# Optimization experiments

Hardware: AMD Instinct MI355X
Metric: run time of the kernel (lower is better)

The kernel has to match this reference:

```python
import jax, jax.numpy as jnp
from jax import lax

D_MODEL = 1024
BATCH = 4
SEQ = 4096
DEPTH = 4

CHUNK = 64
N_MIXERS = 2
FOX_HEADS = 16
FOX_HEAD_DIM = D_MODEL // FOX_HEADS
FOX_Q_BLOCK = 128
FOX_IN = 3 * D_MODEL + FOX_HEADS
GLA_HEADS = 4
GLA_KEY_DIM = D_MODEL // 2
GLA_VAL_DIM = D_MODEL
GLA_DK = GLA_KEY_DIM // GLA_HEADS
GLA_DV = GLA_VAL_DIM // GLA_HEADS
GLA_GATE_RANK = 16
GLA_GATE_TAU = 16.0
GLA_IN = 2 * GLA_KEY_DIM + GLA_VAL_DIM + GLA_GATE_RANK + GLA_VAL_DIM
D_FF = 4 * D_MODEL
EPS = 1e-6
N_FOX_LAYERS = (DEPTH + 1) // 2
N_GLA_LAYERS = DEPTH // 2


def rms_norm(x, g):
    xf = x.astype(jnp.float32)
    y = xf * lax.rsqrt(jnp.mean(xf * xf, axis=-1, keepdims=True) + EPS)
    return (y * g.astype(jnp.float32)).astype(x.dtype)


def fox_mixer(h, w_in, b_f, w_out):
    B, S, _ = h.shape
    H, HD, QB = FOX_HEADS, FOX_HEAD_DIM, FOX_Q_BLOCK
    proj = h @ w_in
    q, k, v, f_logit = jnp.split(proj, [D_MODEL, 2 * D_MODEL, 3 * D_MODEL], axis=-1)
    q = q.reshape(B, S, H, HD)
    k = k.reshape(B, S, H, HD)
    v = v.reshape(B, S, H, HD)
    log_f = jax.nn.log_sigmoid((f_logit + b_f).astype(jnp.float32))
    c = jnp.cumsum(log_f, axis=1).transpose(0, 2, 1)
    nqb = S // QB
    q_blocks = q.reshape(B, nqb, QB, H, HD).transpose(1, 0, 3, 2, 4)
    cq_blocks = c.reshape(B, H, nqb, QB).transpose(2, 0, 1, 3)
    t_blocks = jnp.arange(S).reshape(nqb, QB)
    k_pos = jnp.arange(S)
    scale = HD ** -0.5

    def block(args):
        qb, cqb, tb = args
        logits = jnp.einsum('bhqd,bshd->bhqs', qb, k).astype(jnp.float32) * scale
        logits = logits + cqb[..., :, None] - c[:, :, None, :]
        mask = k_pos[None, :] <= tb[:, None]
        logits = jnp.where(mask, logits, -jnp.inf)
        p = jax.nn.softmax(logits, axis=-1)
        return jnp.einsum('bhqs,bshd->bqhd', p.astype(v.dtype), v)

    o = lax.map(block, (q_blocks, cq_blocks, t_blocks))
    o = o.transpose(1, 0, 2, 3, 4).reshape(B, S, D_MODEL)
    return o @ w_out


def gla_mixer(h, w_in, w_gate_up, b_gate, g_norm, w_out):
    B, S, _ = h.shape
    H, DK, DV, C = GLA_HEADS, GLA_DK, GLA_DV, CHUNK
    n = S // C
    proj = h @ w_in
    splits = [GLA_KEY_DIM, 2 * GLA_KEY_DIM, 2 * GLA_KEY_DIM + GLA_VAL_DIM,
              2 * GLA_KEY_DIM + GLA_VAL_DIM + GLA_GATE_RANK]
    q, k, v, z_lr, r = jnp.split(proj, splits, axis=-1)
    g = jax.nn.log_sigmoid((z_lr @ w_gate_up + b_gate).astype(jnp.float32)) / GLA_GATE_TAU

    def to_chunks(t, d):
        return t.astype(jnp.float32).reshape(B, n, C, H, d).transpose(1, 0, 3, 2, 4)

    qc = to_chunks(q, DK) * (DK ** -0.5)
    kc = to_chunks(k, DK)
    vc = to_chunks(v, DV)
    bc = jnp.cumsum(to_chunks(g, DK), axis=3)
    causal = jnp.tril(jnp.ones((C, C), dtype=bool))

    def step(state, inp):
        qj, kj, vj, bj = inp
        diff = bj[:, :, :, None, :] - bj[:, :, None, :, :]
        decay = jnp.exp(jnp.where(causal[:, :, None], diff, -jnp.inf))
        attn = jnp.einsum('bhtk,bhsk,bhtsk->bhts', qj, kj, decay)
        o = jnp.einsum('bhts,bhsv->bhtv', attn, vj) + \
            jnp.einsum('bhtk,bhkv->bhtv', qj * jnp.exp(bj), state)
        b_last = bj[:, :, -1, :]
        k_dec = kj * jnp.exp(b_last[:, :, None, :] - bj)
        state = state * jnp.exp(b_last)[..., None] + jnp.einsum('bhsk,bhsv->bhkv', k_dec, vj)
        return state, o

    state0 = jnp.zeros((B, H, DK, DV), jnp.float32)
    _, o = lax.scan(step, state0, (qc, kc, vc, bc))
    o = o.transpose(1, 0, 3, 2, 4).reshape(B, S, H, DV)
    o = o * lax.rsqrt(jnp.mean(o * o, axis=-1, keepdims=True) + EPS) * g_norm.astype(jnp.float32)
    o = o * jax.nn.silu(r.astype(jnp.float32)).reshape(B, S, H, DV)
    return o.reshape(B, S, D_MODEL).astype(h.dtype) @ w_out


def sqrelu_mlp(h, w_up, w_down):
    return jnp.square(jax.nn.relu(h @ w_up)) @ w_down


def setup_inputs(seed: int = 0) -> dict:
    key = jax.random.key(seed)
    ks = jax.random.split(key, 14)
    D = D_MODEL
    nrm = jax.random.normal
    x = nrm(ks[0], (BATCH, SEQ, D), jnp.float32)
    fox_w_in = nrm(ks[1], (N_FOX_LAYERS, D, FOX_IN), jnp.float32) * D ** -0.5
    fox_b_f = jax.random.uniform(ks[2], (N_FOX_LAYERS, FOX_HEADS), jnp.float32, 0.0, 3.0)
    fox_w_out = nrm(ks[3], (N_FOX_LAYERS, D, D), jnp.float32) * D ** -0.5
    gla_w_in = nrm(ks[4], (N_GLA_LAYERS, D, GLA_IN), jnp.float32) * D ** -0.5
    gla_w_gate_up = nrm(ks[5], (N_GLA_LAYERS, GLA_GATE_RANK, GLA_KEY_DIM), jnp.float32) * GLA_GATE_RANK ** -0.5
    gla_b_gate = 0.1 * nrm(ks[6], (N_GLA_LAYERS, GLA_KEY_DIM), jnp.float32)
    gla_norm_g = 1.0 + 0.05 * nrm(ks[7], (N_GLA_LAYERS, GLA_DV), jnp.float32)
    gla_w_out = nrm(ks[8], (N_GLA_LAYERS, GLA_VAL_DIM, D), jnp.float32) * GLA_VAL_DIM ** -0.5
    mlp_w_up = nrm(ks[9], (DEPTH, D, D_FF), jnp.float32) * D ** -0.5
    mlp_w_down = nrm(ks[10], (DEPTH, D_FF, D), jnp.float32) * D_FF ** -0.5
    norm_mix_g = 1.0 + 0.05 * nrm(ks[11], (DEPTH, D), jnp.float32)
    norm_mlp_g = 1.0 + 0.05 * nrm(ks[12], (DEPTH, D), jnp.float32)
    norm_final_g = 1.0 + 0.05 * nrm(ks[13], (D,), jnp.float32)
    return {'x': x, 'fox_w_in': fox_w_in, 'fox_b_f': fox_b_f, 'fox_w_out': fox_w_out,
            'gla_w_in': gla_w_in, 'gla_w_gate_up': gla_w_gate_up, 'gla_b_gate': gla_b_gate,
            'gla_norm_g': gla_norm_g, 'gla_w_out': gla_w_out,
            'mlp_w_up': mlp_w_up, 'mlp_w_down': mlp_w_down,
            'norm_mix_g': norm_mix_g, 'norm_mlp_g': norm_mlp_g, 'norm_final_g': norm_final_g}


def reference(x, fox_w_in, fox_b_f, fox_w_out, gla_w_in, gla_w_gate_up, gla_b_gate,
              gla_norm_g, gla_w_out, mlp_w_up, mlp_w_down, norm_mix_g, norm_mlp_g,
              norm_final_g):
    h = x
    for i in range(DEPTH):
        j = i // N_MIXERS
        hn = rms_norm(h, norm_mix_g[i])
        if i % N_MIXERS == 0:
            h = h + fox_mixer(hn, fox_w_in[j], fox_b_f[j], fox_w_out[j])
        else:
            h = h + gla_mixer(hn, gla_w_in[j], gla_w_gate_up[j], gla_b_gate[j],
                              gla_norm_g[j], gla_w_out[j])
        h = h + sqrelu_mlp(rms_norm(h, norm_mlp_g[i]), mlp_w_up[i], mlp_w_down[i])
    return rms_norm(h, norm_final_g)
```

## Files before the change

### kernel.hip

```cpp
#include <hip/hip_cooperative_groups.h>
#include <hip/hip_runtime.h>
#include <cstdio>
#include <cstdint>
namespace pg8 {
#define PG8_LAS __attribute__((address_space(3)))
typedef unsigned short bf16_t;
typedef short bf16x8 __attribute__((ext_vector_type(8)));
typedef float f32x4 __attribute__((ext_vector_type(4)));
typedef unsigned u32x4 __attribute__((ext_vector_type(4)));
constexpr int BM = 256, BK = 64, HALF = 128, HTB = HALF * BK * 2  , STAGE_BYTES = 8 * HTB, NXCD = 8, WGM = 8;

__host__ __device__ __forceinline__ int lds_byte(int r, int c) { const int st = (r >> 4) * 2 + (c >> 5), rr = r & 15, cc = c & 31, ob = rr * 64 + cc * 2; return st * 1024 + (ob ^ (((ob >> 9) & 1) << 5)); }
__host__ __device__ __forceinline__ void stage_rc(int b, int& R, int& C) { const int st = b / 1024, sb = b % 1024, swz = sb ^ (((sb >> 9) & 1) << 5); R = (st >> 1) * 16 + swz / 64; C = (st & 1) * 32 + (swz % 64) / 2; }
__host__ __device__ __forceinline__ int perm32(int rho) { const int n = rho >> 4, i = rho & 15; return 8 * (i >> 2) + 4 * n + (i & 3); }

struct Unit { int pm, pn; };
struct Gemm { const bf16_t* A; const bf16_t* Bt; int M, N, K; };

struct StaticOrder {
    int nM, nN, nwg, G, c;
    __host__ __device__ void init(int M, int N, int G_, int c_) { nM = M / BM; nN = N / BM; nwg = nM * nN; G = G_; c = c_; }
    __host__ __device__ bool next(int i, Unit& u) const {
        const long L = (long)i * G + c; if (L >= nwg) return false;
        int wgid = (int)L; { const int q = nwg / NXCD, r = nwg % NXCD, xcd = wgid % NXCD, off = wgid / NXCD; wgid = (xcd < r ? xcd * (q + 1) : r * (q + 1) + (xcd - r) * q) + off; }
// ... 346 lines not shown
    l_reg+=sacc; \
    if(GK){DMA_K((t)+3,sl_cur);} if(GV){DMA_V((t)+1,sl_next);} \
    CMASK(C0,C1,t); \
    { float a=MX3(C0[0],C0[1],C1[0]),b=MX3(C0[2],C0[3],C1[1]); a=MX3(a,C1[2],C1[3]); \
      _Pragma("unroll") for(int r=4;r<16;r+=4){a=MX3(a,C0[r],C0[r+1]);b=MX3(b,C0[r+2],C0[r+3]);a=MX3(a,C1[r],C1[r+1]);b=MX3(b,C1[r+2],C1[r+3]);} \
      float rm=__builtin_fmaxf(a,b); { auto rr=__builtin_amdgcn_permlane32_swap(__float_as_uint(rm),__float_as_uint(rm),false,false); rm=__builtin_fmaxf(__uint_as_float(rr[0]),__uint_as_float(rr[1])); } \
      resc=false; \
      if(__builtin_expect(__any(rm>(float)THRL),0)){ const float dl=__builtin_fmaxf(rm,0.f); mhat+=dl; nm-=dl; \
        _Pragma("unroll") for(int r=0;r<16;++r){C0[r]-=dl;C1[r]-=dl;} \
        const float f=__builtin_amdgcn_exp2f(-dl); l_reg*=f; if(hi==0)wsf[r32]=f; resc=true; } } \
    SBAR(); \
    GAPB(o[0]=__builtin_amdgcn_mfma_f32_32x32x16_bf16(PAF(0),VFR(0),o[0],0,0,0), C0,0); \
    GAPB(o[1]=__builtin_amdgcn_mfma_f32_32x32x16_bf16(PAF(0),VFR(4),o[1],0,0,0), C0,4); \
    KRD(GL,0); GAPB(o[0]=__builtin_amdgcn_mfma_f32_32x32x16_bf16(PAF(1),VFR(1),o[0],0,0,0), C0,8); \
    KRD(GL,1); GAPB(o[1]=__builtin_amdgcn_mfma_f32_32x32x16_bf16(PAF(1),VFR(5),o[1],0,0,0), C0,12); \
    KRD(GL,2); GAPB(o[0]=__builtin_amdgcn_mfma_f32_32x32x16_bf16(PAF(2),VFR(2),o[0],0,0,0), C1,0); \
    KRD(GL,3); GAPB(o[1]=__builtin_amdgcn_mfma_f32_32x32x16_bf16(PAF(2),VFR(6),o[1],0,0,0), C1,4); \
    GAPB(o[0]=__builtin_amdgcn_mfma_f32_32x32x16_bf16(PAF(3),VFR(3),o[0],0,0,0), C1,8); \
    GAPB(o[1]=__builtin_amdgcn_mfma_f32_32x32x16_bf16(PAF(3),VFR(7),o[1],0,0,0), C1,12); \
    }while(0)
  int t=1;
  #undef CMASK
  #define CMASK(P0,P1,t) do{}while(0)
  for(;t+5<NT;t+=2){
    STEP(pB0,pB1,pA0,pA1,t,true,true,true);     WAIT_BAR(2); RESC(); ROT();
    STEP(pA0,pA1,pB0,pB1,t+1,true,true,true);   WAIT_BAR(2); RESC(); ROT();
  }
  #undef CMASK
  #define CMASK(P0,P1,t) do{int jb_=(t)-(NT-4); if(jb_>=0)cmask(P0,P1,jb_,qrel,hi);}while(0)
  #define ENDW(tt) do{ if((tt)+3<NT){WAIT_BAR(2);} else if((tt)+2<NT){WAIT_BAR(1);} else {WAIT_BAR(0);} }while(0)
  for(;t+1<NT;t+=2){
    STEP(pB0,pB1,pA0,pA1,t,(t+3<NT),(t+1<NT),(t+1<NT));       ENDW(t);   RESC(); ROT();
    STEP(pA0,pA1,pB0,pB1,t+1,(t+4<NT),(t+2<NT),(t+2<NT));     ENDW(t+1); RESC(); ROT();
  }
  STEP(pB0,pB1,pA0,pA1,NT-1,false,false,false); RESC();
  { float sacc=pB0[0]+pB0[1]; _Pragma("unroll") for(int r=2;r<16;++r)sacc+=pB0[r]; _Pragma("unroll") for(int r=0;r<16;++r)sacc+=pB1[r]; l_reg+=sacc;
    pw0=(u32x4){PKW(pB0,0),PKW(pB0,2),PKW(pB0,4),PKW(pB0,6)};pw1=(u32x4){PKW(pB0,8),PKW(pB0,10),PKW(pB0,12),PKW(pB0,14)};pw2=(u32x4){PKW(pB1,0),PKW(pB1,2),PKW(pB1,4),PKW(pB1,6)};pw3=(u32x4){PKW(pB1,8),PKW(pB1,10),PKW(pB1,12),PKW(pB1,14)};
    SBAR(); pv(o,vb0+sl_cur,PAF(0),PAF(1),PAF(2),PAF(3)); }
  #undef PKW
  #undef PAF
  #undef VFR
  #undef PIN
  #undef MX3
  #undef GAPA
  #undef GAPB
  #undef EX
  #undef VRD
  #undef KRD
  #undef STEP
  #undef ENDW
  {auto rr=__builtin_amdgcn_permlane32_swap(__float_as_uint(l_reg),__float_as_uint(l_reg),false,false);l_reg=__uint_as_float(rr[0])+__uint_as_float(rr[1]);}
  if(hi==0)wsf[32+r32]=l_reg;asm volatile("s_waitcnt lgkmcnt(0)":::"memory");
  float rli[16];
  #pragma unroll
  for(int r=0;r<16;++r)rli[r]=__builtin_amdgcn_rcpf(wsf[32+crow(r,hi)]);
  bf16*Ow=O+(rowbase+q0+wid*QBLK)*DM+h*D;
  { bf16*stg=(bf16*)(shm+LDS_OST)+wid*2048;
    #pragma unroll
    for(int r=0;r<16;++r){const int orow=crow(r,hi);
      #pragma unroll
      for(int d0=0;d0<2;++d0)stg[orow*64+d0*32+r32]=__float2bfloat16(o[d0][r]*rli[r]);}
    asm volatile("s_waitcnt lgkmcnt(0)":::"memory");
    #pragma unroll
    for(int i=0;i<4;++i){const int row=i*8+(lane>>3),ch=lane&7; const u32x4 v=*(const u32x4*)(stg+row*64+ch*8); ATTN_STORE16(Ow+(long)row*DM+ch*8,v);} }
  asm volatile("s_waitcnt lgkmcnt(0)\n\ts_barrier":::"memory");
  #undef DMA_K
  #undef DMA_V
  #undef CMASK
  #undef START
  #undef RESC
  #undef ROT
}
constexpr int ATTN_LDS_BYTES=LDS_BYTES;
struct AttnTensors { const bf16* Q; const bf16* K; const bf16* V; bf16* O; };
struct AttnUnit { int bh; int qb; };
#undef BIASINIT
#undef SBAR
#undef WAIT_BAR
}
namespace cg = cooperative_groups;
constexpr int NWAVES = 8;
constexpr int BATCH = 4, SEQ = 4096, D = 1024, M = BATCH * SEQ, FF = 4096, DEPTH = 4, NIN = 3072, WIN_LD = 3088;
constexpr int N_PHASES = 26;
#ifndef MK_ONE_LAUNCH
#define MK_ONE_LAUNCH 1
#endif
constexpr size_t MiB = 1u << 20;
constexpr size_t WS_SSQ = 0;
constexpr size_t WS_SMALL = 1 * MiB;
constexpr size_t WS_EB = 2 * MiB;
constexpr size_t WS_W = 4 * MiB, W_STRIDE = 25 * MiB;
constexpr size_t W_IN = 0, W_SM = 6 * MiB, W_O = 7 * MiB, W_UP = 9 * MiB, W_DN = 17 * MiB;
constexpr size_t WS_HB = 54 * MiB;
constexpr size_t WS_Q = 86 * MiB, WS_K = 118 * MiB, WS_V = 150 * MiB, WS_LS = 182 * MiB;
constexpr size_t WS_U = 86 * MiB;
constexpr size_t WS_END = 246 * MiB;
constexpr int LDS_BYTES = 147456;
constexpr int CKL_OFF = 86016;
static_assert(attn_body::ATTN_LDS_BYTES <= CKL_OFF && CKL_OFF + 16384 <= 131072, "LDS map");

#define LAS __attribute__((address_space(3)))
typedef unsigned short bf16;
typedef unsigned v4u __attribute__((ext_vector_type(4)));
typedef unsigned v2u __attribute__((ext_vector_type(2)));
typedef float f32x4 __attribute__((ext_vector_type(4)));
typedef short bf16x8 __attribute__((ext_vector_type(8)));
#define LDS_WAIT() asm volatile("s_waitcnt lgkmcnt(0)" ::: "memory")
__device__ __forceinline__ unsigned pk2(float lo, float hi) { return pg8::cvt_pk_bf16(lo, hi); }
__device__ __forceinline__ float bf2f(unsigned short v) { return __uint_as_float((unsigned)v << 16); }
__device__ __forceinline__ float bflo(unsigned w) { return __uint_as_float(w << 16); }
__device__ __forceinline__ float bfhi(unsigned w) { return __uint_as_float(w & 0xffff0000u); }
__device__ __forceinline__ float log_sigmoid(float x) { return __builtin_fminf(x, 0.f) - log1pf(__expf(-__builtin_fabsf(x))); }
__device__ __forceinline__ float wave_sum(float v) {
#pragma unroll
    for (int o = 1; o < 64; o <<= 1) v += __shfl_xor(v, o);
    return v;
}

struct Args { const float* in[14]; float* out; unsigned char* ws; int ph_lo, ph_hi; };

__device__ __forceinline__ void transpose_item(const float* W, int ldw, int src_col0, const float* gain, bf16* WT, int K, int dst_row0, int nblk, LAS float* scr, int item, int lane) {
    const int kb = item / nblk, nb = item % nblk, k0 = 64 * kb, n0 = 32 * nb;
#pragma unroll 8
    for (int i = 0; i < 32; ++i) { const int kk = 2 * i + (lane >> 5); float w = W[(size_t)(k0 + kk) * ldw + src_col0 + n0 + (lane & 31)]; if (gain) w *= gain[k0 + kk]; scr[kk * 33 + (lane & 31)] = w; }
    LDS_WAIT(); asm volatile("" ::: "memory");
    const int c = lane & 7;
#pragma unroll
    for (int j = 0; j < 4; ++j) { const int n = (lane >> 3) + 8 * j; const LAS float* s = scr + (8 * c) * 33 + n;
        v4u o; o.x = pk2(s[0 * 33], s[1 * 33]); o.y = pk2(s[2 * 33], s[3 * 33]); o.z = pk2(s[4 * 33], s[5 * 33]); o.w = pk2(s[6 * 33], s[7 * 33]);
        *(v4u*)(WT + (size_t)(dst_row0 + n0 + n) * K + k0 + 8 * c) = o; }
    LDS_WAIT(); asm volatile("" ::: "memory");
}

__device__ __forceinline__ void convert_layer_weights(const Args& a, int L, LAS unsigned char* lds, int gw, int NGW, int wave, int lane) {
    LAS float* scr = (LAS float*)(lds + wave * 16384);
    unsigned char* wb = a.ws + WS_W + (size_t)(L & 1) * W_STRIDE;
    const int j = L >> 1; const bool fox = (L & 1) == 0;
    const float* Win = (fox ? a.in[1] : a.in[4]) + (size_t)j * D * WIN_LD;
    const float* Wo = (fox ? a.in[3] : a.in[8]) + (size_t)j * D * D;
    const float* Wup = a.in[9] + (size_t)L * D * FF; const float* Wdn = a.in[10] + (size_t)L * FF * D;
    const float* gmix = a.in[11] + L * D; const float* gmlp = a.in[12] + L * D;
    const int colB = fox ? 2048 : 2064, colS = fox ? 3072 : 2048;
    constexpr int I_A = 16 * 64, I_B = 16 * 32, I_O = 16 * 32, I_U = 16 * 128, I_D = 64 * 32, NITEMS = I_A + I_B + I_O + I_U + I_D;
    for (int it = gw; it < NITEMS; it += NGW) {
        int r = it;
        if (r < I_A) { transpose_item(Win, WIN_LD, 0, gmix, (bf16*)(wb + W_IN), D, 0, 64, scr, r, lane); continue; } r -= I_A;
        if (r < I_B) { transpose_item(Win, WIN_LD, colB, gmix, (bf16*)(wb + W_IN), D, 2048, 32, scr, r, lane); continue; } r -= I_B;
        if (r < I_O) { transpose_item(Wo, D, 0, nullptr, (bf16*)(wb + W_O), D, 0, 32, scr, r, lane); continue; } r -= I_O;
        if (r < I_U) { transpose_item(Wup, FF, 0, gmlp, (bf16*)(wb + W_UP), D, 0, 128, scr, r, lane); continue; } r -= I_U;
        transpose_item(Wdn, D, 0, nullptr, (bf16*)(wb + W_DN), FF, 0, 32, scr, r, lane);
    }
    bf16* wsm = (bf16*)(wb + W_SM);
    for (int e = gw * 64 + lane; e < 16 * D; e += NGW * 64) { const int k = e >> 4, n = e & 15; wsm[n * D + k] = (bf16)(pk2(Win[(size_t)k * WIN_LD + colS + n] * gmix[k], 0.f) & 0xffffu); }
}

namespace gla {
constexpr int H = 4, DK = 128, DV = 256, C = 64, NCH = SEQ / C;
constexpr int VT_LD = 72, KT_LD = 72, QT_LD = 136;
__device__ __forceinline__ f32x4 mfma16(bf16x8 a, bf16x8 b, f32x4 c) { return __builtin_amdgcn_mfma_f32_16x16x32_bf16(a, b, c, 0, 0, 0); }
__device__ __forceinline__ void stage_vT(const bf16* vsrc, LAS bf16* VT, int tid) {
#pragma unroll
    for (int c = 0; c < 4; ++c) { const int idx = tid + 512 * c, t = idx >> 5, d8 = idx & 31; const v4u w = *(const v4u*)(vsrc + (size_t)t * 1024 + d8 * 8);
        LAS bf16* p = VT + (d8 * 8) * VT_LD + t;
        p[0 * VT_LD] = (bf16)(w.x & 0xffffu); p[1 * VT_LD] = (bf16)(w.x >> 16); p[2 * VT_LD] = (bf16)(w.y & 0xffffu); p[3 * VT_LD] = (bf16)(w.y >> 16);
        p[4 * VT_LD] = (bf16)(w.z & 0xffffu); p[5 * VT_LD] = (bf16)(w.z >> 16); p[6 * VT_LD] = (bf16)(w.w & 0xffffu); p[7 * VT_LD] = (bf16)(w.w >> 16); }
}
__device__ __forceinline__ void g1_unit(int u, bf16* QK, const bf16* V, const float* zlr, const float* wg, const float* bg, bf16* LS, float* EB, LAS unsigned char* lds, int tid, int wave, int lane) {
    const int b = u >> 8, j = (u >> 2) & 63, h = u & 3, lsid = (b * 4 + h) * 64 + j; const size_t tok0 = (size_t)b * SEQ + 64 * j;
    LAS bf16* KT = (LAS bf16*)lds; LAS bf16* VT = (LAS bf16*)(lds + 18432); LAS float* ZL = (LAS float*)(lds + 55296); LAS float* TOT = (LAS float*)(lds + 59392); LAS float* EBL = (LAS float*)(lds + 61440);
    const int d = tid & 127, tq = tid >> 7;
    if (tid < 256) ((LAS f32x4*)ZL)[tid] = ((const f32x4*)(zlr + tok0 * 16))[tid];
    float w[16];
#pragma unroll
    for (int r = 0; r < 16; ++r) w[r] = wg[r * 512 + h * 128 + d];
    const float bgd = bg[h * 128 + d];
    stage_vT(V + tok0 * 1024 + h * 256, VT, tid);
    __syncthreads();
    float bc[16]; float run = 0.f;
#pragma unroll
    for (int i = 0; i < 16; ++i) { const int t = 16 * tq + i; float z = bgd;
#pragma unroll
        for (int r4 = 0; r4 < 4; ++r4) { const f32x4 zz = ((const LAS f32x4*)ZL)[t * 4 + r4]; z += zz[0] * w[4 * r4] + zz[1] * w[4 * r4 + 1] + zz[2] * w[4 * r4 + 2] + zz[3] * w[4 * r4 + 3]; }
        run += log_sigmoid(z) * (1.0f / 16.0f); bc[i] = run; }
    TOT[tq * 128 + d] = run;
    __syncthreads();
    float pre = 0.f, blast = 0.f;
#pragma unroll
    for (int q = 0; q < 4; ++q) { const float tv = TOT[q * 128 + d]; if (q < tq) pre += tv; blast += tv; }
    const float eblast = __expf(blast);
    if (tq == 0) { EB[(size_t)lsid * 128 + d] = eblast; EBL[d] = eblast; }
    unsigned kpk[8];
    bf16* qp = QK + tok0 * 1024 + h * 128 + d;
#pragma unroll
    for (int i = 0; i < 16; i += 2) {
        float kt2[2];
#pragma unroll
        for (int e = 0; e < 2; ++e) { const int t = 16 * tq + i + e; const float bb = bc[i + e] + pre; const float eb = __expf(bb);
            const float qv = bf2f(qp[(size_t)t * 1024]), kv = bf2f(qp[(size_t)t * 1024 + 512]);
            const float qt = qv * eb * 0.08838834764831845f, kt = kv * __builtin_amdgcn_rcpf(eb);
            const unsigned pq = pk2(qt, kt); qp[(size_t)t * 1024] = (bf16)(pq & 0xffffu); qp[(size_t)t * 1024 + 512] = (bf16)(pq >> 16); kt2[e] = kt; }
        kpk[i >> 1] = pk2(kt2[0], kt2[1]); }
    { LAS v4u* kd = (LAS v4u*)(KT + d * KT_LD + 16 * tq); kd[0] = (v4u){kpk[0], kpk[1], kpk[2], kpk[3]}; kd[1] = (v4u){kpk[4], kpk[5], kpk[6], kpk[7]}; }
    __syncthreads();
    const int fr = lane & 15, fq = lane >> 4;
    f32x4 acc[2][8];
#pragma unroll
    for (int mt = 0; mt < 2; ++mt)
#pragma unroll
        for (int nt = 0; nt < 8; ++nt) acc[mt][nt] = (f32x4){0.f, 0.f, 0.f, 0.f};
#pragma unroll
    for (int ks = 0; ks < 2; ++ks) { bf16x8 vf[2];
#pragma unroll
        for (int mt = 0; mt < 2; ++mt) vf[mt] = *(const LAS bf16x8*)(VT + (32 * wave + 16 * mt + fr) * VT_LD + ks * 32 + fq * 8);
#pragma unroll
        for (int nt = 0; nt < 8; ++nt) { const bf16x8 kf = *(const LAS bf16x8*)(KT + (16 * nt + fr) * KT_LD + ks * 32 + fq * 8);
#pragma unroll
            for (int mt = 0; mt < 2; ++mt) acc[mt][nt] = mfma16(kf, vf[mt], acc[mt][nt]); } }
    bf16* lsp = LS + (size_t)lsid * 32768;
#pragma unroll
    for (int nt = 0; nt < 8; ++nt) { const f32x4 e4 = *(const LAS f32x4*)(EBL + 16 * nt + 4 * fq);
#pragma unroll
        for (int mt = 0; mt < 2; ++mt) { const f32x4 v = acc[mt][nt] * e4; v2u o; o.x = pk2(v[0], v[1]); o.y = pk2(v[2], v[3]);
            *(v2u*)(lsp + (size_t)(32 * wave + 16 * mt + fr) * 128 + 16 * nt + 4 * fq) = o; } }
    __syncthreads();
}
__device__ __forceinline__ void g2_scan(bf16* LS, const float* EB, int gtid, int nthreads) {
    for (int e = gtid; e < 16 * 8192; e += nthreads) { const int bh = e >> 13, off = (e & 8191) * 4;
        bf16* base = LS + (size_t)bh * 64 * 32768 + off; const float* ebp = EB + (size_t)bh * 64 * 128 + (off & 127);
        f32x4 S = (f32x4){0.f, 0.f, 0.f, 0.f};
#pragma unroll 9
        for (int j = 0; j < 63; ++j) { const v2u l = *(const v2u*)(base + (size_t)j * 32768); const f32x4 a = *(const f32x4*)(ebp + j * 128);
            S[0] = a[0] * S[0] + bflo(l.x); S[1] = a[1] * S[1] + bfhi(l.x); S[2] = a[2] * S[2] + bflo(l.y); S[3] = a[3] * S[3] + bfhi(l.y);
            v2u o; o.x = pk2(S[0], S[1]); o.y = pk2(S[2], S[3]); *(v2u*)(base + (size_t)j * 32768) = o; } }
}
__device__ __forceinline__ void g3_unit(int u, const bf16* QK, const bf16* V, bf16* R, const bf16* LS, const float* gnorm, LAS unsigned char* lds, int tid, int wave, int lane) {
    const int b = u >> 8, j = (u >> 2) & 63, h = u & 3, lsid = (b * 4 + h) * 64 + j; const size_t tok0 = (size_t)b * SEQ + 64 * j;
    LAS bf16* QT = (LAS bf16*)lds; LAS bf16* KT = (LAS bf16*)(lds + 17408); LAS bf16* VT = (LAS bf16*)(lds + 34816); LAS bf16* AT = (LAS bf16*)(lds + 71680); LAS float* RS = (LAS float*)(lds + 80896);
#pragma unroll
    for (int c = 0; c < 2; ++c) { const int idx = tid + 512 * c, t = idx >> 4, c8 = idx & 15; const bf16* src = QK + (tok0 + t) * 1024 + h * 128 + c8 * 8;
        *(LAS v4u*)(QT + t * QT_LD + c8 * 8) = *(const v4u*)src; *(LAS v4u*)(KT + t * QT_LD + c8 * 8) = *(const v4u*)(src + 512); }
    stage_vT(V + tok0 * 1024 + h * 256, VT, tid);
    __syncthreads();
    const int fr = lane & 15, fq = lane >> 4, tm = wave >> 1, hh = wave & 1;
#pragma unroll
    for (int e = 0; e < 2; ++e) { const int sn = 2 * hh + e; f32x4 a = (f32x4){0.f, 0.f, 0.f, 0.f};
        if (sn <= tm) {
#pragma unroll
            for (int ks = 0; ks < 4; ++ks) { const bf16x8 qf = *(const LAS bf16x8*)(QT + (16 * tm + fr) * QT_LD + ks * 32 + fq * 8); const bf16x8 kf = *(const LAS bf16x8*)(KT + (16 * sn + fr) * QT_LD + ks * 32 + fq * 8);
                a = mfma16(kf, qf, a); }
#pragma unroll
            for (int i = 0; i < 4; ++i) if (16 * sn + 4 * fq + i > 16 * tm + fr) a[i] = 0.f; }
        v2u o; o.x = pk2(a[0], a[1]); o.y = pk2(a[2], a[3]); *(LAS v2u*)(AT + (16 * tm + fr) * VT_LD + 16 * sn + 4 * fq) = o; }
    __syncthreads();
    f32x4 acc[8];
#pragma unroll
    for (int nt = 0; nt < 8; ++nt) acc[nt] = (f32x4){0.f, 0.f, 0.f, 0.f};
#pragma unroll
    for (int ks = 0; ks < 2; ++ks) { const bf16x8 af = *(const LAS bf16x8*)(AT + (16 * tm + fr) * VT_LD + ks * 32 + fq * 8);
#pragma unroll
        for (int nt = 0; nt < 8; ++nt) { const bf16x8 vf = *(const LAS bf16x8*)(VT + (128 * hh + 16 * nt + fr) * VT_LD + ks * 32 + fq * 8); acc[nt] = mfma16(vf, af, acc[nt]); } }
    if (j > 0) { const bf16* sp = LS + (size_t)(lsid - 1) * 32768 + (size_t)(128 * hh + fr) * 128 + fq * 8;
#pragma unroll
        for (int ks = 0; ks < 4; ++ks) { const bf16x8 qf = *(const LAS bf16x8*)(QT + (16 * tm + fr) * QT_LD + ks * 32 + fq * 8);
#pragma unroll
            for (int nt = 0; nt < 8; ++nt) { const bf16x8 sf = *(const bf16x8*)(sp + (size_t)nt * 16 * 128 + ks * 32); acc[nt] = mfma16(sf, qf, acc[nt]); } } }
    float ss = 0.f;
#pragma unroll
    for (int nt = 0; nt < 8; ++nt) ss += (acc[nt][0] * acc[nt][0] + acc[nt][1] * acc[nt][1]) + (acc[nt][2] * acc[nt][2] + acc[nt][3] * acc[nt][3]);
    ss += __shfl_xor(ss, 16); ss += __shfl_xor(ss, 32);
    if (fq == 0) RS[(16 * tm + fr) * 2 + hh] = ss;
    __syncthreads();
    const float rinv = __builtin_amdgcn_rsqf((RS[(16 * tm + fr) * 2] + RS[(16 * tm + fr) * 2 + 1]) * (1.0f / 256.0f) + 1e-6f);
    bf16* rp = R + (tok0 + 16 * tm + fr) * 1024 + h * 256 + 128 * hh + 4 * fq;
#pragma unroll
    for (int nt = 0; nt < 8; ++nt) { const f32x4 gn = *(const f32x4*)(gnorm + 128 * hh + 16 * nt + 4 * fq); const v2u rw = *(const v2u*)(rp + 16 * nt);
        const float r0 = bflo(rw.x), r1 = bfhi(rw.x), r2 = bflo(rw.y), r3 = bfhi(rw.y);
        const float o0 = acc[nt][0] * rinv * gn[0] * r0 * __builtin_amdgcn_rcpf(1.f + __expf(-r0)), o1 = acc[nt][1] * rinv * gn[1] * r1 * __builtin_amdgcn_rcpf(1.f + __expf(-r1));
        const float o2 = acc[nt][2] * rinv * gn[2] * r2 * __builtin_amdgcn_rcpf(1.f + __expf(-r2)), o3 = acc[nt][3] * rinv * gn[3] * r3 * __builtin_amdgcn_rcpf(1.f + __expf(-r3));
        v2u o; o.x = pk2(o0, o1); o.y = pk2(o2, o3); *(v2u*)(rp + 16 * nt) = o; }
    __syncthreads();
}
}

#define SEAM() do { if (ph + 1 < hi) grid.sync(); } while (0)
template <int L> __device__ __forceinline__ void run_layer(const Args& args, cg::grid_group& grid, LAS unsigned char* lds, unsigned char* lds_raw, int lo, int hi) {
    const int G = gridDim.x, bx = blockIdx.x, vcu = (G % 8 == 0) ? (bx % 8) * (G / 8) + bx / 8 : bx, NGW = G * NWAVES;
    unsigned char* ws = args.ws;
    float* ssqp = (float*)(ws + WS_SSQ); float* smallb = (float*)(ws + WS_SMALL); float* EB = (float*)(ws + WS_EB);
    bf16* HB = (bf16*)(ws + WS_HB); bf16* QB = (bf16*)(ws + WS_Q); bf16* KB = (bf16*)(ws + WS_K); bf16* VB = (bf16*)(ws + WS_V); bf16* LS = (bf16*)(ws + WS_LS); bf16* UB = (bf16*)(ws + WS_U);
    float* Hres = args.out;
    int ph = 1 + (L / 2) * 12 + (L % 2) * 5;
#define THREAD_VARS() int tid = threadIdx.x; asm volatile("" : "+v"(tid)); const int lane = tid & 63, wave = __builtin_amdgcn_readfirstlane(tid >> 6), gw = vcu * NWAVES + wave; (void)lane; (void)gw

        const bool fox = (L & 1) == 0; const int jl = L >> 1;
        unsigned char* wb = ws + WS_W + (size_t)(L & 1) * W_STRIDE;
        if (ph >= lo && ph < hi) { THREAD_VARS();
            if (L == 1 || L == 2) { convert_layer_weights(args, L + 1, lds, gw, NGW, wave, lane); __syncthreads(); }
            pg8::Gemm g{HB, (const bf16*)(wb + W_IN), M, NIN, D}; pg8::StaticOrder S; S.init(M, NIN, G, bx);
            pg8::EpiScaleBf16<0> E{QB, D, ssqp, D, (size_t)(WS_K - WS_Q) / 2, fox ? attn_body::C2 : 1.0f};
            pg8::gemm_phase<pg8::EpiScaleBf16<0>, pg8::StaticOrder, PG8_ALIGN, PG8_SP2>(lds, g, S, E);
            const bf16* wsm = (const bf16*)(wb + W_SM); const int fr = lane & 15, fq = lane >> 4;
            for (int task = gw; task < M / 16; task += NGW) { const int row = task * 16 + fr;
                const bf16* ap = HB + (size_t)row * D + fq * 8; const bf16* bp = wsm + fr * D + fq * 8; f32x4 acc = (f32x4){0.f, 0.f, 0.f, 0.f};
#pragma unroll 8
                for (int s = 0; s < 32; ++s) { const bf16x8 av = *(const bf16x8*)(ap + s * 32); const bf16x8 bv = *(const bf16x8*)(bp + s * 32); acc = __builtin_amdgcn_mfma_f32_16x16x32_bf16(bv, av, acc, 0, 0, 0); }
                const float rs = pg8::row_rstd(ssqp, row); *(f32x4*)(smallb + (size_t)row * 16 + 4 * fq) = acc * rs; }
            SEAM();
        }
        ++ph;
        if (fox) {
            if (ph >= lo && ph < hi) { THREAD_VARS();
                LAS float* ckl = (LAS float*)(lds + CKL_OFF); LAS float* wtot = (LAS float*)(lds + CKL_OFF + 16384);
                const float* bf_ = args.in[2] + jl * 16;
                for (int w = vcu; w < 256; w += G) { const int bh = w >> 2, s4 = w & 3, b = bh >> 4, h = bh & 15;
                    __syncthreads();
                    { const float bfh = bf_[h]; const float* fp = smallb + ((size_t)b * SEQ + 8 * tid) * 16 + h; float v[8]; float run = 0.f;
#pragma unroll
                        for (int i = 0; i < 8; ++i) { run += log_sigmoid(fp[i * 16] + bfh); v[i] = run; }
                        float tot = run;
#pragma unroll
                        for (int o = 1; o < 64; o <<= 1) { const float t = __shfl_up(tot, o); if (lane >= o) tot += t; }
                        if (lane == 63) wtot[wave] = tot;
                        __syncthreads();
                        float basev = tot - run;
                        for (int w2 = 0; w2 < wave; ++w2) basev += wtot[w2];
#pragma unroll
                        for (int i = 0; i < 8; ++i) ckl[8 * tid + i] = (basev + v[i]) * 1.4426950408889634f;
                        __syncthreads(); }
#pragma nounroll
                    for (int i = 0; i < 4; ++i) { const int qb = (i == 0) ? s4 : (i == 1) ? 7 - s4 : (i == 2) ? 8 + s4 : 15 - s4;
                        attn_body::attn_unit<8>(b, h, qb, (const attn_body::bf16*)QB, (const attn_body::bf16*)KB, (const attn_body::bf16*)VB, (attn_body::bf16*)QB, (char*)lds_raw, (attn_body::lds_cfptr)ckl); } }
                SEAM();
            }
            ++ph;
        } else {
            if (ph >= lo && ph < hi) { THREAD_VARS();
                for (int u = bx; u < 1024; u += G) gla::g1_unit(u, QB, KB, smallb, args.in[5] + (size_t)jl * 16 * 512, args.in[6] + jl * 512, LS, EB, lds, tid, wave, lane);
                SEAM();
            }
            ++ph;
            if (ph >= lo && ph < hi) { THREAD_VARS(); gla::g2_scan(LS, EB, bx * 512 + tid, G * 512); SEAM(); }
            ++ph;
            if (ph >= lo && ph < hi) { THREAD_VARS();
                for (int u = bx; u < 1024; u += G) gla::g3_unit(u, QB, KB, VB, LS, args.in[7] + jl * 256, lds, tid, wave, lane);
                SEAM();
            }
            ++ph;
        }
        if (ph >= lo && ph < hi) { THREAD_VARS();
            pg8::Gemm g{fox ? QB : VB, (const bf16*)(wb + W_O), M, D, D}; pg8::StaticOrder S; S.init(M, D, G, bx);
            pg8::EpiRes E{L == 0 ? args.in[0] : Hres, Hres, HB, ssqp, D};
            pg8::gemm_phase<pg8::EpiRes, pg8::StaticOrder, PG8_ALIGN, PG8_SP2>(lds, g, S, E);
            SEAM();
        }
        ++ph;
        if (ph >= lo && ph < hi) { THREAD_VARS();
            pg8::Gemm g{HB, (const bf16*)(wb + W_UP), M, FF, D}; pg8::StaticOrder S; S.init(M, FF, G, bx);
            pg8::EpiScaleBf16<2> E{UB, FF, ssqp, 0, 0, 1.f};
            pg8::gemm_phase<pg8::EpiScaleBf16<2>, pg8::StaticOrder, PG8_ALIGN, PG8_SP2>(lds, g, S, E);
            SEAM();
        }
        ++ph;
        if (ph >= lo && ph < hi) { THREAD_VARS();
            pg8::Gemm g{UB, (const bf16*)(wb + W_DN), M, D, FF}; pg8::StaticOrder S; S.init(M, D, G, bx);
            pg8::EpiRes E{Hres, Hres, HB, ssqp, D};
            pg8::gemm_phase<pg8::EpiRes, pg8::StaticOrder, PG8_ALIGN, PG8_SP2>(lds, g, S, E);
            SEAM();
        }
        ++ph;
    }
#undef SEAM
#undef THREAD_VARS
__global__ void __launch_bounds__(NWAVES * 64, 2) fwd_megakernel(Args args) {
    extern __shared__ __attribute__((aligned(16))) unsigned char lds_raw[];
    cg::grid_group grid = cg::this_grid();
    LAS unsigned char* lds = (LAS unsigned char*)lds_raw;
    const int tid = threadIdx.x, lane = tid & 63, wave = __builtin_amdgcn_readfirstlane(tid >> 6);
    const int G = gridDim.x, bx = blockIdx.x, vcu = (G % 8 == 0) ? (bx % 8) * (G / 8) + bx / 8 : bx;
    const int gw = vcu * NWAVES + wave, NGW = G * NWAVES;
    unsigned char* ws = args.ws;
    float* ssqp = (float*)(ws + WS_SSQ); float* smallb = (float*)(ws + WS_SMALL); float* EB = (float*)(ws + WS_EB);
    bf16* HB = (bf16*)(ws + WS_HB); bf16* QB = (bf16*)(ws + WS_Q); bf16* KB = (bf16*)(ws + WS_K); bf16* VB = (bf16*)(ws + WS_V); bf16* LS = (bf16*)(ws + WS_LS); bf16* UB = (bf16*)(ws + WS_U);
    float* Hres = args.out;
    const int lo = args.ph_lo, hi = args.ph_hi;
    int ph = 0;
#define SEAM() do { if (ph + 1 < hi) grid.sync(); } while (0)

    if (ph >= lo && ph < hi) {
        convert_layer_weights(args, 0, lds, gw, NGW, wave, lane);
        convert_layer_weights(args, 1, lds, gw, NGW, wave, lane);
        const float* x = args.in[0];
        for (int m = gw; m < M; m += NGW) { const f32x4* xr = (const f32x4*)(x + (size_t)m * D) + lane; f32x4 v[4]; float s = 0.f;
#pragma unroll
            for (int jj = 0; jj < 4; ++jj) { v[jj] = xr[64 * jj]; s += (v[jj][0] * v[jj][0] + v[jj][1] * v[jj][1]) + (v[jj][2] * v[jj][2] + v[jj][3] * v[jj][3]); }
            s = wave_sum(s);
            v2u* o8 = (v2u*)(HB + (size_t)m * D) + lane;
#pragma unroll
            for (int jj = 0; jj < 4; ++jj) { v2u o; o.x = pk2(v[jj][0], v[jj][1]); o.y = pk2(v[jj][2], v[jj][3]); o8[64 * jj] = o; }
            if (lane < 16) ssqp[(size_t)m * 16 + lane] = (lane == 0) ? s : 0.f; }
        SEAM();
    }
    ++ph;

    run_layer<0>(args, grid, lds, lds_raw, lo, hi); run_layer<1>(args, grid, lds, lds_raw, lo, hi); run_layer<2>(args, grid, lds, lds_raw, lo, hi); run_layer<3>(args, grid, lds, lds_raw, lo, hi);
    ph = N_PHASES - 1;
    if (ph >= lo && ph < hi) {
        const float* gf = args.in[13];
        for (int m = gw; m < M; m += NGW) { f32x4* xr = (f32x4*)(Hres + (size_t)m * D) + lane; const float rs = pg8::row_rstd(ssqp, m);
#pragma unroll
            for (int jj = 0; jj < 4; ++jj) { const f32x4 gv = ((const f32x4*)gf)[64 * jj + lane]; xr[64 * jj] = xr[64 * jj] * rs * gv; } }
    }
#undef SEAM
}

extern "C" void kernel_launch(void* const* d_in, const int* in_sizes, int n_in, void* d_out, int out_size, void* d_ws, size_t ws_size, hipStream_t stream) {
    static int grid = 0;
    if (grid == 0) {
        if (n_in != 14 || out_size != M * D || ws_size < WS_END) { fprintf(stderr, "kernel_launch: unexpected shapes (n_in %d, out %d, ws %zu)\n", n_in, out_size, ws_size); grid = -1; return; }
        int dev = 0, cus = 0, per_cu = 0;
        (void)hipGetDevice(&dev); (void)hipDeviceGetAttribute(&cus, hipDeviceAttributeMultiprocessorCount, dev);
        if (hipFuncSetAttribute((const void*)fwd_megakernel, hipFuncAttributeMaxDynamicSharedMemorySize, LDS_BYTES) != hipSuccess) { fprintf(stderr, "kernel_launch: hipFuncSetAttribute failed\n"); grid = -1; return; }
        if (hipOccupancyMaxActiveBlocksPerMultiprocessor(&per_cu, (const void*)fwd_megakernel, NWAVES * 64, LDS_BYTES) != hipSuccess || per_cu < 1) { fprintf(stderr, "kernel_launch: occupancy query says %d blocks per CU\n", per_cu); per_cu = 1; }
        (void)hipGetLastError();
        grid = cus * (per_cu < 1 ? 1 : per_cu);
        if (grid > 256) grid = 256;
    }
    if (grid < 0) return;
    Args a{};
    for (int i = 0; i < 14; ++i) a.in[i] = (const float*)d_in[i];
    a.out = (float*)d_out; a.ws = (unsigned char*)d_ws;
#if MK_ONE_LAUNCH
    a.ph_lo = 0; a.ph_hi = N_PHASES;
    void* kargs[] = {&a};
    hipError_t e = hipLaunchCooperativeKernel((const void*)fwd_megakernel, dim3(grid), dim3(NWAVES * 64), kargs, LDS_BYTES, stream);
    if (e != hipSuccess) fprintf(stderr, "kernel_launch: cooperative launch failed: %s (grid %d)\n", hipGetErrorString(e), grid);
#else
    for (int p = 0; p < N_PHASES; ++p) { a.ph_lo = p; a.ph_hi = p + 1; hipLaunchKernelGGL(fwd_megakernel, dim3(grid), dim3(NWAVES * 64), LDS_BYTES, stream, a); }
#endif
}
```

Before: 3.424 ms.

## Replace grid.sync seams with hierarchical per-XCD atomic barrier; add phase-dup probe

Adds a two-level barrier: blocks first arrive on a per-XCD counter, then the last block of each XCD arrives on a top-level counter, and release fans back out per XCD. It replaces cooperative grid.sync at every phase seam except the first, to cut cross-die synchronisation latency. Making g1 and g3 write to separate output pointers and adding a PROBE_DUP macro (off by default) that reruns a chosen phase into scratch buffers supports timing experiments. Risks include a spin-timeout escape that could let blocks run ahead with wrong results, plus an extra memset before every launch.

```diff
diff --git a/kernel.hip b/kernel.hip
--- a/kernel.hip
+++ b/kernel.hip
@@ -452,12 +452,16 @@
 constexpr int NWAVES = 8;
 constexpr int BATCH = 4, SEQ = 4096, D = 1024, M = BATCH * SEQ, FF = 4096, DEPTH = 4, NIN = 3072, WIN_LD = 3088;
 constexpr int N_PHASES = 26;
+#ifndef PROBE_DUP
+#define PROBE_DUP -1
+#endif
 #ifndef MK_ONE_LAUNCH
 #define MK_ONE_LAUNCH 1
 #endif
 constexpr size_t MiB = 1u << 20;
 constexpr size_t WS_SSQ = 0;
 constexpr size_t WS_SMALL = 1 * MiB;
+constexpr size_t WS_BAR = 3 * MiB, BAR_ZERO_BYTES = 16384;
 constexpr size_t WS_EB = 2 * MiB;
 constexpr size_t WS_W = 4 * MiB, W_STRIDE = 25 * MiB;
 constexpr size_t W_IN = 0, W_SM = 6 * MiB, W_O = 7 * MiB, W_UP = 9 * MiB, W_DN = 17 * MiB;
@@ -485,6 +489,74 @@
 #pragma unroll
     for (int o = 1; o < 64; o <<= 1) v += __shfl_xor(v, o);
     return v;
+}
+
+#define XB_TMO      128
+#define XB_XCNT(j)  (256  + 64 * (j))
+#define XB_XSUB(j)  (1280 + 64 * (j))
+#define XB_XGEN(j)  (2304 + 64 * (j))
+#define XB_TOP      3328
+#define XB_TOPGEN   3392
+#define XCD_BAR_WORDS 3456
+#define XB_SPIN_CAP (1u << 18)
+
+__device__ __forceinline__ unsigned xb_ld(unsigned* p)              { return __hip_atomic_load(p, __ATOMIC_RELAXED, __HIP_MEMORY_SCOPE_AGENT); }
+__device__ __forceinline__ unsigned xb_add(unsigned* p, unsigned v) { return __hip_atomic_fetch_add(p, v, __ATOMIC_RELAXED, __HIP_MEMORY_SCOPE_AGENT); }
+__device__ __forceinline__ unsigned xb_xcc_id() { return (unsigned)__builtin_amdgcn_s_getreg((3 << 11) | 20) & 0xFu; }
+#define XB_SPIN(cond, bar) do { unsigned _sp = 0; while (cond) { __builtin_amdgcn_s_sleep(1); \
+    if ((++_sp & 255u) == 0u) { if (xb_ld(&(bar)[XB_TMO])) break; if (_sp > XB_SPIN_CAP) { atomicAdd(&(bar)[XB_TMO], 1u); break; } } } } while (0)
+
+struct XcdBarrier {
+    unsigned* bar; unsigned x;
+    volatile LAS unsigned* st;
+};
+
+__device__ __forceinline__ XcdBarrier xcd_barrier_post(unsigned* bar, volatile LAS unsigned* st) {
+    XcdBarrier b; b.bar = bar; b.x = xb_xcc_id(); b.st = st;
+    if (threadIdx.x == 0) (void)xb_add(&bar[XB_XCNT(b.x)], 1u);
+    return b;
+}
+__device__ __forceinline__ void xcd_barrier_complete(unsigned* bar, unsigned x, unsigned& nloc, unsigned& nx) {
+    const unsigned G = gridDim.x * gridDim.y * gridDim.z;
+    unsigned sum, cnt, mine, sp = 0u;
+    for (;;) {
+        sum = 0u; cnt = 0u; mine = 0u;
+#pragma unroll
+        for (unsigned j = 0; j < 16; ++j) { const unsigned c = xb_ld(&bar[XB_XCNT(j)]); sum += c; cnt += (c > 0u) ? 1u : 0u; mine = (j == x) ? c : mine; }
+        if (sum == G) break;
+        __builtin_amdgcn_s_sleep(1);
+        if ((++sp & 255u) == 0u) { if (xb_ld(&bar[XB_TMO])) break; if (sp > XB_SPIN_CAP) { atomicAdd(&bar[XB_TMO], 1u); break; } }
+    }
+    nloc = mine > 0u ? mine : 1u; nx = cnt > 0u ? cnt : 1u;
+}
+
+__device__ __forceinline__ void xcd_barrier(const XcdBarrier& b) {
+    asm volatile("s_waitcnt vmcnt(0)" ::: "memory");
+    __syncthreads();
+    if (threadIdx.x == 0) {
+        unsigned* bar = b.bar;
+        __builtin_amdgcn_s_waitcnt(0);
+        unsigned nloc = b.st[0], nx = b.st[1];
+        if (nloc == 0u) { xcd_barrier_complete(bar, b.x, nloc, nx); b.st[0] = nloc; b.st[1] = nx; }
+        const unsigned old = xb_add(&bar[XB_XSUB(b.x)], 1u);
+        const unsigned gen = old / nloc;
+        if (old + 1u == (gen + 1u) * nloc) {
+            __builtin_amdgcn_fence(__ATOMIC_RELEASE, "agent");
+            asm volatile("s_waitcnt vmcnt(0)" ::: "memory");
+            const unsigned og = xb_add(&bar[XB_TOP], 1u);
+            const unsigned tg = og / nx;
+            if (og + 1u == (tg + 1u) * nx) xb_add(&bar[XB_TOPGEN], 1u);
+            else XB_SPIN(xb_ld(&bar[XB_TOPGEN]) == tg, bar);
+            __builtin_amdgcn_fence(__ATOMIC_ACQUIRE, "agent");
+            xb_add(&bar[XB_XGEN(b.x)], 1u);
+            asm volatile("s_waitcnt vmcnt(0)" ::: "memory");
+        } else {
+            XB_SPIN(xb_ld(&bar[XB_XGEN(b.x)]) == gen, bar);
+            __builtin_amdgcn_fence(__ATOMIC_ACQUIRE, "agent");
+            asm volatile("s_waitcnt vmcnt(0)" ::: "memory");
+        }
+    }
+    __syncthreads();
 }
 
 struct Args { const float* in[14]; float* out; unsigned char* ws; int ph_lo, ph_hi; };
@@ -535,7 +607,7 @@
         p[0 * VT_LD] = (bf16)(w.x & 0xffffu); p[1 * VT_LD] = (bf16)(w.x >> 16); p[2 * VT_LD] = (bf16)(w.y & 0xffffu); p[3 * VT_LD] = (bf16)(w.y >> 16);
         p[4 * VT_LD] = (bf16)(w.z & 0xffffu); p[5 * VT_LD] = (bf16)(w.z >> 16); p[6 * VT_LD] = (bf16)(w.w & 0xffffu); p[7 * VT_LD] = (bf16)(w.w >> 16); }
 }
-__device__ __forceinline__ void g1_unit(int u, bf16* QK, const bf16* V, const float* zlr, const float* wg, const float* bg, bf16* LS, float* EB, LAS unsigned char* lds, int tid, int wave, int lane) {
+__device__ __forceinline__ void g1_unit(int u, const bf16* QK, bf16* QKout, const bf16* V, const float* zlr, const float* wg, const float* bg, bf16* LS, float* EB, LAS unsigned char* lds, int tid, int wave, int lane) {
     const int b = u >> 8, j = (u >> 2) & 63, h = u & 3, lsid = (b * 4 + h) * 64 + j; const size_t tok0 = (size_t)b * SEQ + 64 * j;
     LAS bf16* KT = (LAS bf16*)lds; LAS bf16* VT = (LAS bf16*)(lds + 18432); LAS float* ZL = (LAS float*)(lds + 55296); LAS float* TOT = (LAS float*)(lds + 59392); LAS float* EBL = (LAS float*)(lds + 61440);
     const int d = tid & 127, tq = tid >> 7;
@@ -560,7 +632,7 @@
     const float eblast = __expf(blast);
     if (tq == 0) { EB[(size_t)lsid * 128 + d] = eblast; EBL[d] = eblast; }
     unsigned kpk[8];
-    bf16* qp = QK + tok0 * 1024 + h * 128 + d;
+    const bf16* qp = QK + tok0 * 1024 + h * 128 + d; bf16* qo = QKout + tok0 * 1024 + h * 128 + d;
 #pragma unroll
     for (int i = 0; i < 16; i += 2) {
         float kt2[2];
@@ -568,7 +640,7 @@
         for (int e = 0; e < 2; ++e) { const int t = 16 * tq + i + e; const float bb = bc[i + e] + pre; const float eb = __expf(bb);
             const float qv = bf2f(qp[(size_t)t * 1024]), kv = bf2f(qp[(size_t)t * 1024 + 512]);
             const float qt = qv * eb * 0.08838834764831845f, kt = kv * __builtin_amdgcn_rcpf(eb);
-            const unsigned pq = pk2(qt, kt); qp[(size_t)t * 1024] = (bf16)(pq & 0xffffu); qp[(size_t)t * 1024 + 512] = (bf16)(pq >> 16); kt2[e] = kt; }
+            const unsigned pq = pk2(qt, kt); qo[(size_t)t * 1024] = (bf16)(pq & 0xffffu); qo[(size_t)t * 1024 + 512] = (bf16)(pq >> 16); kt2[e] = kt; }
         kpk[i >> 1] = pk2(kt2[0], kt2[1]); }
     { LAS v4u* kd = (LAS v4u*)(KT + d * KT_LD + 16 * tq); kd[0] = (v4u){kpk[0], kpk[1], kpk[2], kpk[3]}; kd[1] = (v4u){kpk[4], kpk[5], kpk[6], kpk[7]}; }
     __syncthreads();
@@ -603,7 +675,7 @@
             S[0] = a[0] * S[0] + bflo(l.x); S[1] = a[1] * S[1] + bfhi(l.x); S[2] = a[2] * S[2] + bflo(l.y); S[3] = a[3] * S[3] + bfhi(l.y);
             v2u o; o.x = pk2(S[0], S[1]); o.y = pk2(S[2], S[3]); *(v2u*)(base + (size_t)j * 32768) = o; } }
 }
-__device__ __forceinline__ void g3_unit(int u, const bf16* QK, const bf16* V, bf16* R, const bf16* LS, const float* gnorm, LAS unsigned char* lds, int tid, int wave, int lane) {
+__device__ __forceinline__ void g3_unit(int u, const bf16* QK, const bf16* V, const bf16* R, bf16* Rout, const bf16* LS, const float* gnorm, LAS unsigned char* lds, int tid, int wave, int lane) {
     const int b = u >> 8, j = (u >> 2) & 63, h = u & 3, lsid = (b * 4 + h) * 64 + j; const size_t tok0 = (size_t)b * SEQ + 64 * j;
     LAS bf16* QT = (LAS bf16*)lds; LAS bf16* KT = (LAS bf16*)(lds + 17408); LAS bf16* VT = (LAS bf16*)(lds + 34816); LAS bf16* AT = (LAS bf16*)(lds + 71680); LAS float* RS = (LAS float*)(lds + 80896);
 #pragma unroll
@@ -641,19 +713,19 @@
     if (fq == 0) RS[(16 * tm + fr) * 2 + hh] = ss;
     __syncthreads();
     const float rinv = __builtin_amdgcn_rsqf((RS[(16 * tm + fr) * 2] + RS[(16 * tm + fr) * 2 + 1]) * (1.0f / 256.0f) + 1e-6f);
-    bf16* rp = R + (tok0 + 16 * tm + fr) * 1024 + h * 256 + 128 * hh + 4 * fq;
+    const size_t roff = (tok0 + 16 * tm + fr) * 1024 + h * 256 + 128 * hh + 4 * fq; const bf16* rp = R + roff; bf16* ro = Rout + roff;
 #pragma unroll
     for (int nt = 0; nt < 8; ++nt) { const f32x4 gn = *(const f32x4*)(gnorm + 128 * hh + 16 * nt + 4 * fq); const v2u rw = *(const v2u*)(rp + 16 * nt);
         const float r0 = bflo(rw.x), r1 = bfhi(rw.x), r2 = bflo(rw.y), r3 = bfhi(rw.y);
         const float o0 = acc[nt][0] * rinv * gn[0] * r0 * __builtin_amdgcn_rcpf(1.f + __expf(-r0)), o1 = acc[nt][1] * rinv * gn[1] * r1 * __builtin_amdgcn_rcpf(1.f + __expf(-r1));
         const float o2 = acc[nt][2] * rinv * gn[2] * r2 * __builtin_amdgcn_rcpf(1.f + __expf(-r2)), o3 = acc[nt][3] * rinv * gn[3] * r3 * __builtin_amdgcn_rcpf(1.f + __expf(-r3));
-        v2u o; o.x = pk2(o0, o1); o.y = pk2(o2, o3); *(v2u*)(rp + 16 * nt) = o; }
-    __syncthreads();
-}
-}
-
-#define SEAM() do { if (ph + 1 < hi) grid.sync(); } while (0)
-template <int L> __device__ __forceinline__ void run_layer(const Args& args, cg::grid_group& grid, LAS unsigned char* lds, unsigned char* lds_raw, int lo, int hi) {
+        v2u o; o.x = pk2(o0, o1); o.y = pk2(o2, o3); *(v2u*)(ro + 16 * nt) = o; }
+    __syncthreads();
+}
+}
+
+#define SEAM() do { if (ph + 1 < hi) { if (ph == 0) grid.sync(); else xcd_barrier(bar); } } while (0)
+template <int L> __device__ __forceinline__ void run_layer(const Args& args, cg::grid_group& grid, const XcdBarrier& bar, LAS unsigned char* lds, unsigned char* lds_raw, int lo, int hi) {
     const int G = gridDim.x, bx = blockIdx.x, vcu = (G % 8 == 0) ? (bx % 8) * (G / 8) + bx / 8 : bx, NGW = G * NWAVES;
     unsigned char* ws = args.ws;
     float* ssqp = (float*)(ws + WS_SSQ); float* smallb = (float*)(ws + WS_SMALL); float* EB = (float*)(ws + WS_EB);
@@ -668,6 +740,7 @@
             if (L == 1 || L == 2) { convert_layer_weights(args, L + 1, lds, gw, NGW, wave, lane); __syncthreads(); }
             pg8::Gemm g{HB, (const bf16*)(wb + W_IN), M, NIN, D}; pg8::StaticOrder S; S.init(M, NIN, G, bx);
             pg8::EpiScaleBf16<0> E{QB, D, ssqp, D, (size_t)(WS_K - WS_Q) / 2, fox ? attn_body::C2 : 1.0f};
+            for (int rep_ = 0; rep_ < (ph == PROBE_DUP ? 2 : 1); ++rep_)
             pg8::gemm_phase<pg8::EpiScaleBf16<0>, pg8::StaticOrder, PG8_ALIGN, PG8_SP2>(lds, g, S, E);
             const bf16* wsm = (const bf16*)(wb + W_SM); const int fr = lane & 15, fq = lane >> 4;
             for (int task = gw; task < M / 16; task += NGW) { const int row = task * 16 + fr;
@@ -682,6 +755,7 @@
             if (ph >= lo && ph < hi) { THREAD_VARS();
                 LAS float* ckl = (LAS float*)(lds + CKL_OFF); LAS float* wtot = (LAS float*)(lds + CKL_OFF + 16384);
                 const float* bf_ = args.in[2] + jl * 16;
+                for (int rep_ = 0; rep_ < (ph == PROBE_DUP ? 2 : 1); ++rep_)
                 for (int w = vcu; w < 256; w += G) { const int bh = w >> 2, s4 = w & 3, b = bh >> 4, h = bh & 15;
                     __syncthreads();
                     { const float bfh = bf_[h]; const float* fp = smallb + ((size_t)b * SEQ + 8 * tid) * 16 + h; float v[8]; float run = 0.f;
@@ -699,34 +773,38 @@
                         __syncthreads(); }
 #pragma nounroll
                     for (int i = 0; i < 4; ++i) { const int qb = (i == 0) ? s4 : (i == 1) ? 7 - s4 : (i == 2) ? 8 + s4 : 15 - s4;
-                        attn_body::attn_unit<8>(b, h, qb, (const attn_body::bf16*)QB, (const attn_body::bf16*)KB, (const attn_body::bf16*)VB, (attn_body::bf16*)QB, (char*)lds_raw, (attn_body::lds_cfptr)ckl); } }
+                        attn_body::attn_unit<8>(b, h, qb, (const attn_body::bf16*)QB, (const attn_body::bf16*)KB, (const attn_body::bf16*)VB, (attn_body::bf16*)((ph == PROBE_DUP && rep_ == 0) ? HB : QB), (char*)lds_raw, (attn_body::lds_cfptr)ckl); } }
                 SEAM();
             }
             ++ph;
         } else {
             if (ph >= lo && ph < hi) { THREAD_VARS();
-                for (int u = bx; u < 1024; u += G) gla::g1_unit(u, QB, KB, smallb, args.in[5] + (size_t)jl * 16 * 512, args.in[6] + jl * 512, LS, EB, lds, tid, wave, lane);
+                for (int rep_ = 0; rep_ < (ph == PROBE_DUP ? 2 : 1); ++rep_)
+                for (int u = bx; u < 1024; u += G) gla::g1_unit(u, QB, (ph == PROBE_DUP && rep_ == 0) ? HB : QB, KB, smallb, args.in[5] + (size_t)jl * 16 * 512, args.in[6] + jl * 512, LS, EB, lds, tid, wave, lane);
                 SEAM();
             }
             ++ph;
             if (ph >= lo && ph < hi) { THREAD_VARS(); gla::g2_scan(LS, EB, bx * 512 + tid, G * 512); SEAM(); }
             ++ph;
             if (ph >= lo && ph < hi) { THREAD_VARS();
-                for (int u = bx; u < 1024; u += G) gla::g3_unit(u, QB, KB, VB, LS, args.in[7] + jl * 256, lds, tid, wave, lane);
+                for (int rep_ = 0; rep_ < (ph == PROBE_DUP ? 2 : 1); ++rep_)
+                for (int u = bx; u < 1024; u += G) gla::g3_unit(u, QB, KB, VB, (ph == PROBE_DUP && rep_ == 0) ? HB : VB, LS, args.in[7] + jl * 256, lds, tid, wave, lane);
                 SEAM();
             }
             ++ph;
         }
         if (ph >= lo && ph < hi) { THREAD_VARS();
             pg8::Gemm g{fox ? QB : VB, (const bf16*)(wb + W_O), M, D, D}; pg8::StaticOrder S; S.init(M, D, G, bx);
-            pg8::EpiRes E{L == 0 ? args.in[0] : Hres, Hres, HB, ssqp, D};
-            pg8::gemm_phase<pg8::EpiRes, pg8::StaticOrder, PG8_ALIGN, PG8_SP2>(lds, g, S, E);
+            for (int rep_ = 0; rep_ < (ph == PROBE_DUP ? 2 : 1); ++rep_) {
+            pg8::EpiRes E{L == 0 ? args.in[0] : Hres, (ph == PROBE_DUP && rep_ == 0) ? (float*)LS : Hres, HB, ssqp, D};
+            pg8::gemm_phase<pg8::EpiRes, pg8::StaticOrder, PG8_ALIGN, PG8_SP2>(lds, g, S, E); }
             SEAM();
         }
         ++ph;
         if (ph >= lo && ph < hi) { THREAD_VARS();
             pg8::Gemm g{HB, (const bf16*)(wb + W_UP), M, FF, D}; pg8::StaticOrder S; S.init(M, FF, G, bx);
             pg8::EpiScaleBf16<2> E{UB, FF, ssqp, 0, 0, 1.f};
+            for (int rep_ = 0; rep_ < (ph == PROBE_DUP ? 2 : 1); ++rep_)
             pg8::gemm_phase<pg8::EpiScaleBf16<2>, pg8::StaticOrder, PG8_ALIGN, PG8_SP2>(lds, g, S, E);
             SEAM();
         }
@@ -754,7 +832,11 @@
     float* Hres = args.out;
     const int lo = args.ph_lo, hi = args.ph_hi;
     int ph = 0;
-#define SEAM() do { if (ph + 1 < hi) grid.sync(); } while (0)
+    volatile LAS unsigned* bst = (volatile LAS unsigned*)(lds + 131072 + 64);
+    if (tid < 2) bst[tid] = 0u;
+    __syncthreads();
+    const XcdBarrier bar = xcd_barrier_post((unsigned*)(ws + WS_BAR), bst);
+#define SEAM() do { if (ph + 1 < hi) { if (ph == 0) grid.sync(); else xcd_barrier(bar); } } while (0)
 
     if (ph >= lo && ph < hi) {
         convert_layer_weights(args, 0, lds, gw, NGW, wave, lane);
@@ -772,7 +854,7 @@
     }
     ++ph;
 
-    run_layer<0>(args, grid, lds, lds_raw, lo, hi); run_layer<1>(args, grid, lds, lds_raw, lo, hi); run_layer<2>(args, grid, lds, lds_raw, lo, hi); run_layer<3>(args, grid, lds, lds_raw, lo, hi);
+    run_layer<0>(args, grid, bar, lds, lds_raw, lo, hi); run_layer<1>(args, grid, bar, lds, lds_raw, lo, hi); run_layer<2>(args, grid, bar, lds, lds_raw, lo, hi); run_layer<3>(args, grid, bar, lds, lds_raw, lo, hi);
     ph = N_PHASES - 1;
     if (ph >= lo && ph < hi) {
         const float* gf = args.in[13];
@@ -796,6 +878,7 @@
         if (grid > 256) grid = 256;
     }
     if (grid < 0) return;
+    (void)hipMemsetAsync((char*)d_ws + WS_BAR, 0, BAR_ZERO_BYTES, stream);
     Args a{};
     for (int i = 0; i < 14; ++i) a.in[i] = (const float*)d_in[i];
     a.out = (float*)d_out; a.ws = (unsigned char*)d_ws;
```

Result: faster. 2.867 ms (-16.3%).
